# Performance work log

Hardware: AMD Instinct MI355X
Metric: run time of the kernel (lower is better)

The kernel has to match this reference:

```python
"""Hybrid bidirectional encoder block with parallel head groups (Hymba-style).

Each layer: RMSNorm -> one combined input projection whose columns are split
between two parallel mixer groups that read the same normalised input:
  * group A (512 ch, 8 channel groups): Conformer convolution module
    (GLU -> centred depthwise conv width 31 -> LayerNorm -> swish -> pointwise)
  * group B (8 heads x 64): 2-D neighbourhood attention on a (ROWS, 64) token
    grid, window min(8, ROWS) x 16 clamped at borders, per-head 2-D relative
    position bias.
Each group output gets a per-head RMSNorm and is multiplied by its own SiLU
gate path (Mamba-style widening), the groups are concatenated and sent through
one output projection, then added to the residual. A final RMSNorm follows.

Inputs: x (BATCH, SEQ, D_MODEL) float32 plus per-layer parameters stacked on a
leading DEPTH axis. Output: (BATCH, SEQ, D_MODEL).
"""
import jax, jax.numpy as jnp
from jax import lax

D_MODEL = 1024
BATCH = 2
SEQ = 8192
DEPTH = 1

D_MIX = D_MODEL
CONV_CH = D_MIX // 2
CONV_GROUPS = 8
N_HEADS = 8
HEAD_DIM = 64
ATT_CH = N_HEADS * HEAD_DIM
CONV_WIDTH = 31
GRID_W = 64
MAX_KH = 8
KW = 16
EPS = 1e-6
PROJ_OUT = 3 * CONV_CH + 4 * ATT_CH


def rms_norm(x, g):
    x32 = x.astype(jnp.float32)
    y = x32 * lax.rsqrt(jnp.mean(x32 * x32, axis=-1, keepdims=True) + EPS)
    return (y * g.astype(jnp.float32)).astype(x.dtype)


def layer_norm(x, g, b):
    x32 = x.astype(jnp.float32)
    mu = jnp.mean(x32, axis=-1, keepdims=True)
    var = jnp.mean(jnp.square(x32 - mu), axis=-1, keepdims=True)
    y = (x32 - mu) * lax.rsqrt(var + EPS)
    return (y * g.astype(jnp.float32) + b.astype(jnp.float32)).astype(x.dtype)


def grouped_rms_norm(y, g, n_groups):
    B, T, C = y.shape
    y32 = y.astype(jnp.float32).reshape(B, T, n_groups, C // n_groups)
    y32 = y32 * lax.rsqrt(jnp.mean(y32 * y32, axis=-1, keepdims=True) + EPS)
    return (y32.reshape(B, T, C) * g.astype(jnp.float32)).astype(y.dtype)


def conformer_conv(glu_a, glu_b, dw_w, dw_b, cln_g, cln_b, pw_w, pw_b):
    u = glu_a * jax.nn.sigmoid(glu_b)
    pad = CONV_WIDTH // 2
    u = lax.conv_general_dilated(
        u, dw_w[:, None, :].astype(u.dtype), window_strides=(1,),
        padding=[(pad, pad)], dimension_numbers=("NWC", "WIO", "NWC"),
        feature_group_count=u.shape[-1]) + dw_b
    u = layer_norm(u, cln_g, cln_b)
    u = jax.nn.silu(u)
    return u @ pw_w + pw_b


def neighbourhood_attention(q, k, v, rpb):
    B, T, _ = q.shape
    rows = T // GRID_W
    kh = min(MAX_KH, rows)

    def to_grid(t):
        return t.reshape(B, rows, GRID_W, N_HEADS, HEAD_DIM).transpose(0, 3, 1, 2, 4)

    qg, kg, vg = to_grid(q), to_grid(k), to_grid(v)
    scale = HEAD_DIM ** -0.5

    row_ids = jnp.arange(rows)
    row_start = jnp.clip(row_ids - kh // 2, 0, rows - kh)
    col_ids = jnp.arange(GRID_W)
    col_start = jnp.clip(col_ids - KW // 2, 0, GRID_W - KW)
    col_idx = col_start[:, None] + jnp.arange(KW)[None, :]
    col_rel = col_idx - col_ids[:, None] + (KW - 1)

    def one_row(args):
        r, rs = args
        q_row = lax.dynamic_index_in_dim(qg, r, axis=2, keepdims=False)
        k_rows = lax.dynamic_slice_in_dim(kg, rs, kh, axis=2)
        v_rows = lax.dynamic_slice_in_dim(vg, rs, kh, axis=2)
        k_win = k_rows[:, :, :, col_idx, :]
        v_win = v_rows[:, :, :, col_idx, :]
        s = jnp.einsum("bhwd,bhiwjd->bhwij", q_row, k_win).astype(jnp.float32) * scale
        row_rel = rs + jnp.arange(kh) - r + (MAX_KH - 1)
        bias = rpb[:, row_rel[:, None, None], col_rel[None, :, :]]
        s = s + bias.transpose(0, 2, 1, 3).astype(jnp.float32)[None]
        p = jax.nn.softmax(s.reshape(B, N_HEADS, GRID_W, kh * KW), axis=-1)
        p = p.reshape(B, N_HEADS, GRID_W, kh, KW).astype(v.dtype)
        return jnp.einsum("bhwij,bhiwjd->bhwd", p, v_win)

    out = lax.map(one_row, (row_ids, row_start))
    return out.transpose(1, 0, 3, 2, 4).reshape(B, T, ATT_CH)


def setup_inputs(seed: int = 0) -> dict:
    key = jax.random.key(seed)
    ks = jax.random.split(key, 16)
    f32 = jnp.float32
    nrm = lambda k, s: jax.random.normal(k, s, f32)
    return {
        "x": nrm(ks[0], (BATCH, SEQ, D_MODEL)),
        "ln_g": 1.0 + 0.01 * nrm(ks[1], (DEPTH, D_MODEL)),
        "w_in": nrm(ks[2], (DEPTH, D_MODEL, PROJ_OUT)) * D_MODEL ** -0.5,
        "b_in": 0.01 * nrm(ks[3], (DEPTH, PROJ_OUT)),
        "dw_w": nrm(ks[4], (DEPTH, CONV_WIDTH, CONV_CH)) * CONV_WIDTH ** -0.5,
        "dw_b": 0.01 * nrm(ks[5], (DEPTH, CONV_CH)),
        "cln_g": 1.0 + 0.01 * nrm(ks[6], (DEPTH, CONV_CH)),
        "cln_b": 0.01 * nrm(ks[7], (DEPTH, CONV_CH)),
        "pw_w": nrm(ks[8], (DEPTH, CONV_CH, CONV_CH)) * CONV_CH ** -0.5,
        "pw_b": 0.01 * nrm(ks[9], (DEPTH, CONV_CH)),
        "rpb": 0.02 * nrm(ks[10], (DEPTH, N_HEADS, 2 * MAX_KH - 1, 2 * KW - 1)),
        "gn_conv_g": 1.0 + 0.01 * nrm(ks[11], (DEPTH, CONV_CH)),
        "gn_att_g": 1.0 + 0.01 * nrm(ks[12], (DEPTH, ATT_CH)),
        "w_out": nrm(ks[13], (DEPTH, D_MIX, D_MODEL)) * D_MIX ** -0.5,
        "final_g": 1.0 + 0.01 * nrm(ks[14], (D_MODEL,)),
    }


def reference(x, ln_g, w_in, b_in, dw_w, dw_b, cln_g, cln_b, pw_w, pw_b, rpb,
              gn_conv_g, gn_att_g, w_out, final_g):
    h = x
    cuts = [CONV_CH, 2 * CONV_CH, 3 * CONV_CH, 3 * CONV_CH + ATT_CH,
            3 * CONV_CH + 2 * ATT_CH, 3 * CONV_CH + 3 * ATT_CH]
    for l in range(DEPTH):
        hn = rms_norm(h, ln_g[l])
        proj = hn @ w_in[l] + b_in[l]
        glu_a, glu_b, z_conv, q, k, v, z_att = jnp.split(proj, cuts, axis=-1)
        y_conv = conformer_conv(glu_a, glu_b, dw_w[l], dw_b[l], cln_g[l], cln_b[l],
                                pw_w[l], pw_b[l])
        y_att = neighbourhood_attention(q, k, v, rpb[l])
        y_conv = grouped_rms_norm(y_conv, gn_conv_g[l], CONV_GROUPS) * jax.nn.silu(z_conv)
        y_att = grouped_rms_norm(y_att, gn_att_g[l], N_HEADS) * jax.nn.silu(z_att)
        y = jnp.concatenate([y_conv, y_att], axis=-1)
        h = h + y @ w_out[l]
    return rms_norm(h, final_g)
```

## Files before the change

kernel.hip:

```cpp
#include <hip/hip_runtime.h>
#include <hip/hip_cooperative_groups.h>
#include <cstdio>
#include <cstdint>
namespace cg = cooperative_groups;
namespace pg8 {
#define PG8_LAS __attribute__((address_space(3)))
typedef unsigned short bf16_t;
typedef short bf16x8 __attribute__((ext_vector_type(8)));
typedef float f32x4 __attribute__((ext_vector_type(4)));
typedef unsigned u32x4 __attribute__((ext_vector_type(4)));
constexpr int BM = 256, BK = 64, HALF = 128, HTB = HALF * BK * 2  , STAGE_BYTES = 8 * HTB, NXCD = 8, WGM = 8;

__host__ __device__ __forceinline__ int lds_byte(int r, int c) { const int st = (r >> 4) * 2 + (c >> 5), rr = r & 15, cc = c & 31, ob = rr * 64 + cc * 2; return st * 1024 + (ob ^ (((ob >> 9) & 1) << 5)); }
__host__ __device__ __forceinline__ void stage_rc(int b, int& R, int& C) { const int st = b / 1024, sb = b % 1024, swz = sb ^ (((sb >> 9) & 1) << 5); R = (st >> 1) * 16 + swz / 64; C = (st & 1) * 32 + (swz % 64) / 2; }
__host__ __device__ __forceinline__ int perm32(int rho) { const int n = rho >> 4, i = rho & 15; return 8 * (i >> 2) + 4 * n + (i & 3); }

struct Unit { int pm, pn; };
struct Gemm { const bf16_t* A; const bf16_t* Bt; int M, N, K; };

struct StaticOrder {
    int nM, nN, nwg, G, c;
    __host__ __device__ void init(int M, int N, int G_, int c_) { nM = M / BM; nN = N / BM; nwg = nM * nN; G = G_; c = c_; }
    __host__ __device__ bool next(int i, Unit& u) const {
        const long L = (long)i * G + c; if (L >= nwg) return false;
        int wgid = (int)L; { const int q = nwg / NXCD, r = nwg % NXCD, xcd = wgid % NXCD, off = wgid / NXCD; wgid = (xcd < r ? xcd * (q + 1) : r * (q + 1) + (xcd - r) * q) + off; }
        const int nig = WGM * nN, gid = wgid / nig, fm = gid * WGM, gsz = (nM - fm) < WGM ? (nM - fm) : WGM;
        u.pm = fm + ((wgid % nig) % gsz); u.pn = (wgid % nig) / gsz; return true;
    }
    __device__ __forceinline__ void a_ready(const Unit&) const {}
    __device__ __forceinline__ void done(const Unit&) const {}
};

template <int REP> struct RepOrder : StaticOrder {
    __host__ __device__ bool next(int i, Unit& u) const {
        if constexpr (REP > 1) { const int per = (nwg - c + G - 1) / G; if (i >= per * REP) return false; i %= per; }
        return StaticOrder::next(i, u);
    }
};
__device__ __forceinline__ unsigned cvt_pk_bf16(float lo, float hi) { unsigned r; asm volatile("v_cvt_pk_bf16_f32 %0, %1, %2" : "=v"(r) : "v"(lo), "v"(hi)); return r; }

__device__ __forceinline__ float sigmoidf_(float v) { return __builtin_amdgcn_rcpf(1.0f + __expf(-v)); }
struct EpiIn {
    static constexpr bool PERM = true, AFTER_DRAIN = false;
    bf16_t* P; const float* bias; const float* rstd; size_t bufstride;
    __device__ __forceinline__ void operator()(const f32x4 (&acc)[2][2][4][2], const Unit& u, int wr, int wc, int fr, int fq) const {
        const int row0 = u.pm * BM + wr * 64 + fr;
        const int cb = u.pn * BM + wc * 32 + 8 * fq;
        f32x4 bv[2][2];
#pragma unroll
        for (int bj = 0; bj < 2; ++bj)
#pragma unroll
            for (int n = 0; n < 2; ++n) bv[bj][n] = *(const f32x4*)(bias + cb + bj * HALF + 4 * n);
        if (u.pn < 4) {
            bf16_t* base = P + (128 * u.pn + wc * 32 + 8 * fq);
#pragma unroll
            for (int ai = 0; ai < 2; ++ai)
#pragma unroll
                for (int m = 0; m < 4; ++m) {
                    const int row = row0 + ai * HALF + m * 16; const float rs = rstd[row];
                    f32x4 a0 = acc[ai][0][m][0] * rs + bv[0][0], a1 = acc[ai][0][m][1] * rs + bv[0][1];
                    f32x4 b0 = acc[ai][1][m][0] * rs + bv[1][0], b1 = acc[ai][1][m][1] * rs + bv[1][1];
#pragma unroll
                    for (int j = 0; j < 4; ++j) { a0[j] *= sigmoidf_(b0[j]); a1[j] *= sigmoidf_(b1[j]); }
                    u32x4 w; w.x = cvt_pk_bf16(a0[0], a0[1]); w.y = cvt_pk_bf16(a0[2], a0[3]); w.z = cvt_pk_bf16(a1[0], a1[1]); w.w = cvt_pk_bf16(a1[2], a1[3]);
                    *(u32x4*)(base + (size_t)row * 512) = w;
                }
        } else {
            const int t = (u.pn - 4) >> 1;
            bf16_t* base = P + (size_t)(t + 1) * bufstride + ((u.pn - 4) & 1) * 256 + wc * 32 + 8 * fq;
            const bool gate = (t == 0) || (t == 4); const float sc = (t == 1) ? 0.125f : 1.0f;
#pragma unroll
            for (int ai = 0; ai < 2; ++ai)
#pragma unroll
                for (int m = 0; m < 4; ++m) {
                    const int row = row0 + ai * HALF + m * 16; const float rs = rstd[row];
#pragma unroll
                    for (int bj = 0; bj < 2; ++bj) {
                        f32x4 v0 = acc[ai][bj][m][0] * rs + bv[bj][0], v1 = acc[ai][bj][m][1] * rs + bv[bj][1];
                        if (gate) {
#pragma unroll
                            for (int j = 0; j < 4; ++j) { v0[j] *= sigmoidf_(v0[j]); v1[j] *= sigmoidf_(v1[j]); }
                        }
                        v0 = v0 * sc; v1 = v1 * sc;
                        u32x4 w; w.x = cvt_pk_bf16(v0[0], v0[1]); w.y = cvt_pk_bf16(v0[2], v0[3]); w.z = cvt_pk_bf16(v1[0], v1[1]); w.w = cvt_pk_bf16(v1[2], v1[3]);
                        *(u32x4*)(base + (size_t)row * 512 + bj * HALF) = w;
                    }
                }
        }
    }
};
struct EpiOut {
    static constexpr bool PERM = true, AFTER_DRAIN = false;
    const float* x; float* out; float* sspart;
    __device__ __forceinline__ void operator()(const f32x4 (&acc)[2][2][4][2], const Unit& u, int wr, int wc, int fr, int fq) const {
        const int row0 = u.pm * BM + wr * 64 + fr;
        const int col0 = u.pn * BM + wc * 32 + 8 * fq;
#pragma unroll
        for (int ai = 0; ai < 2; ++ai)
#pragma unroll
            for (int m = 0; m < 4; ++m) {
                const int row = row0 + ai * HALF + m * 16; float ss = 0.f;
#pragma unroll
                for (int bj = 0; bj < 2; ++bj) {
                    const size_t off = (size_t)row * 1024 + col0 + bj * HALF;
                    const f32x4 x0 = *(const f32x4*)(x + off), x1 = *(const f32x4*)(x + off + 4);
                    const f32x4 h0 = x0 + acc[ai][bj][m][0], h1 = x1 + acc[ai][bj][m][1];
                    *(f32x4*)(out + off) = h0; *(f32x4*)(out + off + 4) = h1;
                    ss += (h0[0] * h0[0] + h0[1] * h0[1]) + (h0[2] * h0[2] + h0[3] * h0[3]) + (h1[0] * h1[0] + h1[1] * h1[1]) + (h1[2] * h1[2] + h1[3] * h1[3]);
                }
                ss += __shfl_xor(ss, 16); ss += __shfl_xor(ss, 32);
                if (fq == 0) sspart[(size_t)row * 16 + u.pn * 4 + wc] = ss;
            }
    }
};

template <class Epi, class Sched, bool ALIGN_EPI = false, bool SP2 = false>
__device__ __forceinline__ void gemm_phase(PG8_LAS unsigned char* lds, const Gemm g, const Sched& S, const Epi& E) {
    const int tid = threadIdx.x, wid = __builtin_amdgcn_readfirstlane(tid >> 6), lane = tid & 63, wr = wid >> 2, wc = wid & 3, fr = lane & 15, fq = lane >> 4;
    const int K = g.K, nt = K / BK;
    unsigned voffA[2], voffB[2];
#pragma unroll
    for (int i = 0; i < 2; ++i) { int R, C; stage_rc(tid * 16 + i * 8192, R, C); const int Rb = Epi::PERM ? ((R & ~31) + perm32(R & 31)) : R;
        voffA[i] = (unsigned)(R * K + C) * 2u; voffB[i] = (unsigned)(Rb * K + C) * 2u; }
    const size_t kstep = (size_t)(BK * 2);
    const size_t hstep = (size_t)HALF * K * 2;
    const size_t tstep = 2 * hstep;
    const unsigned ldsw = (unsigned)wid * 1024u;
    const int aoff = lds_byte(wr * 64 + fr, fq * 8), boff = lds_byte(wc * 32 + fr, fq * 8);
#define PG8_SA(b, h) (((b) * 2 + (h)) * HTB)
#define PG8_SB(b, h) ((4 + (b) * 2 + (h)) * HTB)
#define PG8_STAGE(bufoff, gbase, voff) do { _Pragma("unroll") for (int _i = 0; _i < 2; ++_i) \
        __builtin_amdgcn_global_load_lds((const unsigned*)((const char*)(gbase) + (voff)[_i]), (PG8_LAS unsigned*)(lds + (bufoff) + ldsw + _i * 8192), 16, 0, 0); } while (0)
#define PG8_LDA(dst, b, h) do { _Pragma("unroll") for (int m = 0; m < 4; ++m) _Pragma("unroll") for (int k = 0; k < 2; ++k) dst[m][k] = *(const PG8_LAS bf16x8*)(lds + PG8_SA(b, h) + aoff + m * 2048 + k * 1024); } while (0)
#define PG8_LDB(dst, b, h) do { _Pragma("unroll") for (int n = 0; n < 2; ++n) _Pragma("unroll") for (int k = 0; k < 2; ++k) dst[n][k] = *(const PG8_LAS bf16x8*)(lds + PG8_SB(b, h) + boff + n * 2048 + k * 1024); } while (0)
#define PG8_MMA(ai, bj, At, Bt) do { __builtin_amdgcn_s_setprio(1); _Pragma("unroll") for (int m = 0; m < 4; ++m) _Pragma("unroll") for (int n = 0; n < 2; ++n) _Pragma("unroll") for (int k = 0; k < 2; ++k) \
        acc[ai][bj][m][n] = __builtin_amdgcn_mfma_f32_16x16x32_bf16(Bt[n][k], At[m][k], acc[ai][bj][m][n], 0, 0, 0); __builtin_amdgcn_s_setprio(0); } while (0)
#define PG8_WAIT_V(n) asm volatile("s_waitcnt vmcnt(" #n ")" ::: "memory")
#define PG8_WAIT_L(n) asm volatile("s_waitcnt lgkmcnt(" #n ")" ::: "memory")
#define PG8_BAR __builtin_amdgcn_s_barrier()
#define PG8_SCHED __builtin_amdgcn_sched_barrier(0)
    Unit cur, nxt; int ui = 0;
    if (!S.next(0, cur)) return;
    f32x4 acc[2][2][4][2];
#pragma unroll
    for (int a = 0; a < 2; ++a)
#pragma unroll
        for (int b = 0; b < 2; ++b)
#pragma unroll
            for (int m = 0; m < 4; ++m)
#pragma unroll
                for (int n = 0; n < 2; ++n) acc[a][b][m][n] = (f32x4){0.f, 0.f, 0.f, 0.f};
    bf16x8 At[4][2], B0[2][2], B1[2][2];
    const char* cA = (const char*)g.A + (size_t)cur.pm * tstep; const char* cB = (const char*)g.Bt + (size_t)cur.pn * tstep;
    S.a_ready(cur);
    if constexpr (SP2) {
        PG8_STAGE(PG8_SB(0, 0), cB, voffB); PG8_STAGE(PG8_SB(0, 1), cB + hstep, voffB); PG8_STAGE(PG8_SA(0, 0), cA, voffA); PG8_STAGE(PG8_SA(0, 1), cA + hstep, voffA);
        if (wr == 1) PG8_BAR;
        PG8_WAIT_V(2); PG8_BAR;
        PG8_STAGE(PG8_SB(1, 0), cB + kstep, voffB); PG8_STAGE(PG8_SA(1, 0), cA + kstep, voffA); PG8_STAGE(PG8_SB(1, 1), cB + hstep + kstep, voffB);
        PG8_WAIT_V(6); PG8_BAR;
    } else {
        PG8_STAGE(PG8_SB(0, 0), cB, voffB); PG8_STAGE(PG8_SA(0, 0), cA, voffA); PG8_STAGE(PG8_SB(0, 1), cB + hstep, voffB); PG8_STAGE(PG8_SA(0, 1), cA + hstep, voffA);
        if (wr == 1) PG8_BAR;
        PG8_WAIT_V(4); PG8_BAR;
        PG8_STAGE(PG8_SB(1, 0), cB + kstep, voffB); PG8_STAGE(PG8_SA(1, 0), cA + kstep, voffA); PG8_STAGE(PG8_SB(1, 1), cB + hstep + kstep, voffB);
        PG8_WAIT_V(6); PG8_BAR;
    }
    for (;;) {
        const bool has_next = S.next(ui + 1, nxt);
        const char* nA = has_next ? (const char*)g.A + (size_t)nxt.pm * tstep : cA; const char* nB = has_next ? (const char*)g.Bt + (size_t)nxt.pn * tstep : cB;
        for (int t = 0; t < nt; t += 2) {
            const bool last = (t == nt - 2);
            const char* a1 = cA + (size_t)(t + 1) * kstep;
            const char* a2 = last ? nA : cA + (size_t)(t + 2) * kstep; const char* b2 = last ? nB : cB + (size_t)(t + 2) * kstep;
            const char* a3 = a2 + kstep; const char* b3 = b2 + kstep;
            if (last && has_next) S.a_ready(nxt);
            if constexpr (SP2) {
            PG8_LDB(B0, 0, 0); PG8_LDB(B1, 0, 1); PG8_SCHED; PG8_LDA(At, 0, 0); PG8_STAGE(PG8_SA(1, 1), a1 + hstep, voffA);
            PG8_WAIT_V(8); PG8_WAIT_L(0); PG8_BAR; PG8_MMA(0, 0, At, B0); PG8_MMA(0, 1, At, B1); PG8_BAR; PG8_SCHED;
            PG8_LDA(At, 0, 1); PG8_STAGE(PG8_SB(0, 0), b2, voffB); PG8_STAGE(PG8_SB(0, 1), b2 + hstep, voffB); PG8_STAGE(PG8_SA(0, 0), a2, voffA);
            PG8_WAIT_V(8); PG8_WAIT_L(0); PG8_BAR; PG8_MMA(1, 0, At, B0); PG8_MMA(1, 1, At, B1); PG8_BAR; PG8_SCHED;
            PG8_LDB(B0, 1, 0); PG8_LDB(B1, 1, 1); PG8_SCHED; PG8_LDA(At, 1, 0); PG8_STAGE(PG8_SA(0, 1), a2 + hstep, voffA);
            PG8_WAIT_V(8); PG8_WAIT_L(0); PG8_BAR; PG8_MMA(0, 0, At, B0); PG8_MMA(0, 1, At, B1); PG8_BAR; PG8_SCHED;
            PG8_LDA(At, 1, 1); PG8_STAGE(PG8_SB(1, 0), b3, voffB); PG8_STAGE(PG8_SB(1, 1), b3 + hstep, voffB); PG8_STAGE(PG8_SA(1, 0), a3, voffA);
            PG8_WAIT_V(8); PG8_WAIT_L(0); PG8_BAR; PG8_MMA(1, 0, At, B0); PG8_MMA(1, 1, At, B1); PG8_BAR; PG8_SCHED;
            } else {
            PG8_LDB(B0, 0, 0); PG8_SCHED; PG8_LDA(At, 0, 0); PG8_STAGE(PG8_SA(1, 1), a1 + hstep, voffA);
            PG8_WAIT_L(8); PG8_BAR; PG8_WAIT_L(0); PG8_MMA(0, 0, At, B0); PG8_BAR; PG8_SCHED;
            PG8_LDB(B1, 0, 1); PG8_STAGE(PG8_SB(0, 0), b2, voffB);
            PG8_BAR; PG8_WAIT_L(0); PG8_MMA(0, 1, At, B1); PG8_BAR;
            PG8_LDA(At, 0, 1); PG8_STAGE(PG8_SA(0, 0), a2, voffA);
            PG8_BAR; PG8_WAIT_L(0); PG8_MMA(1, 0, At, B0); PG8_BAR; PG8_SCHED;
            PG8_STAGE(PG8_SB(0, 1), b2 + hstep, voffB);
            PG8_WAIT_V(6); PG8_BAR; PG8_MMA(1, 1, At, B1); PG8_BAR;
            PG8_LDB(B0, 1, 0); PG8_SCHED; PG8_LDA(At, 1, 0); PG8_STAGE(PG8_SA(0, 1), a2 + hstep, voffA);
            PG8_WAIT_L(8); PG8_BAR; PG8_WAIT_L(0); PG8_MMA(0, 0, At, B0); PG8_BAR; PG8_SCHED;
            PG8_LDB(B1, 1, 1); PG8_STAGE(PG8_SB(1, 0), b3, voffB);
            PG8_BAR; PG8_WAIT_L(0); PG8_MMA(0, 1, At, B1); PG8_BAR;
            PG8_LDA(At, 1, 1); PG8_STAGE(PG8_SA(1, 0), a3, voffA);
            PG8_BAR; PG8_WAIT_L(0); PG8_MMA(1, 0, At, B0); PG8_BAR; PG8_SCHED;
            PG8_STAGE(PG8_SB(1, 1), b3 + hstep, voffB);
            PG8_WAIT_V(6); PG8_BAR; PG8_MMA(1, 1, At, B1); PG8_BAR;
            }
        }
        if constexpr (ALIGN_EPI) { if (wr == 0) PG8_BAR; }
        if constexpr (!Epi::AFTER_DRAIN) { E(acc, cur, wr, wc, fr, fq); S.done(cur); }
        if (!has_next) break;
#pragma unroll
        for (int a = 0; a < 2; ++a)
#pragma unroll
            for (int b = 0; b < 2; ++b)
#pragma unroll
                for (int m = 0; m < 4; ++m)
#pragma unroll
                    for (int n = 0; n < 2; ++n) acc[a][b][m][n] = (f32x4){0.f, 0.f, 0.f, 0.f};
        cur = nxt; cA = nA; cB = nB; ++ui;
        if constexpr (ALIGN_EPI) { if (wr == 1) PG8_BAR; }
    }
    PG8_WAIT_V(0);
    if constexpr (!ALIGN_EPI) { if (wr == 0) PG8_BAR; }
    PG8_BAR;
    if constexpr (Epi::AFTER_DRAIN) { E.fused(acc, cur, wr, wc, fr, fq, lds, wid, lane); S.done(cur); }
#undef PG8_SA
#undef PG8_SB
#undef PG8_STAGE
#undef PG8_LDA
#undef PG8_LDB
#undef PG8_MMA
#undef PG8_WAIT_V
#undef PG8_WAIT_L
#undef PG8_BAR
#undef PG8_SCHED
}
}

#ifndef MK_LAUNCHES
#define MK_LAUNCHES 1
#endif
#ifndef REP_P0
#define REP_P0 1
#endif
#ifndef REP_P1
#define REP_P1 1
#endif
#ifndef REP_P3
#define REP_P3 1
#endif
typedef unsigned short bf16;
typedef short bf16x8 __attribute__((ext_vector_type(8)));
typedef short s16x4 __attribute__((ext_vector_type(4)));
typedef float f32x4 __attribute__((ext_vector_type(4)));
typedef float f32x16 __attribute__((ext_vector_type(16)));
typedef unsigned u32x4 __attribute__((ext_vector_type(4)));
typedef unsigned u32x2 __attribute__((ext_vector_type(2)));
#define LASX __attribute__((address_space(3)))

constexpr int BATCH = 2, SEQ = 8192, D = 1024, M = BATCH * SEQ, NPROJ = 3584;
constexpr float EPS = 1e-6f;
constexpr size_t MiB = 1u << 20;
constexpr size_t WS_WIN = 1 * MiB, WS_WOUT = 9 * MiB, WS_PW = 11 * MiB, WS_BIAS = 12 * MiB, WS_RSTD = 12 * MiB + 65536, WS_SSP = 13 * MiB;
constexpr size_t WS_XB = 16 * MiB, WS_P = 48 * MiB, WS_Y = 144 * MiB, WS_END = 176 * MiB;
constexpr size_t PBUF = (size_t)M * 512;
constexpr int LDS_BYTES = 147456;
constexpr int NTHREADS = 512, NWAVES = 8;

__device__ __forceinline__ float bf_lo(unsigned u) { return __builtin_bit_cast(float, u << 16); }
__device__ __forceinline__ float bf_hi(unsigned u) { return __builtin_bit_cast(float, u & 0xffff0000u); }
__device__ __forceinline__ unsigned pkbf(float lo, float hi) { unsigned r; asm("v_cvt_pk_bf16_f32 %0, %1, %2" : "=v"(r) : "v"(lo), "v"(hi)); return r; }
__device__ __forceinline__ float wave_sum(float v) {
#pragma unroll
    for (int o = 1; o < 64; o <<= 1) v += __shfl_xor(v, o);
    return v;
}
#define LDS_WAIT() asm volatile("s_waitcnt lgkmcnt(0)" ::: "memory")

__device__ __forceinline__ int colmap(int n) {
    if (n >= 1024) return n;
    if (n < 512) return 256 * (n >> 7) + (n & 127);
    n -= 512; return 256 * (n >> 7) + 128 + (n & 127);
}
__device__ __forceinline__ void transpose_item(const float* __restrict__ W, const float* __restrict__ g, int K, int N, bf16* WT, bool remap, float* scr, int item, int lane) {
    const int nblk = N / 32, kb = item / nblk, nb = item % nblk, k0 = 64 * kb, n0 = 32 * nb;
#pragma unroll 8
    for (int i = 0; i < 32; ++i) { const int kk = 2 * i + (lane >> 5); float v = W[(size_t)(k0 + kk) * N + n0 + (lane & 31)]; if (g) v *= g[k0 + kk]; scr[kk * 33 + (lane & 31)] = v; }
    LDS_WAIT();
    const int c = lane & 7; const int row_off = remap ? colmap(n0) : n0;
#pragma unroll
    for (int j = 0; j < 4; ++j) { const int n = (lane >> 3) + 8 * j; const float* s = scr + (8 * c) * 33 + n;
        u32x4 o; o.x = pkbf(s[0 * 33], s[1 * 33]); o.y = pkbf(s[2 * 33], s[3 * 33]); o.z = pkbf(s[4 * 33], s[5 * 33]); o.w = pkbf(s[6 * 33], s[7 * 33]);
        *(u32x4*)(WT + (size_t)(row_off + n) * K + k0 + 8 * c) = o; }
    LDS_WAIT();
}

struct Args { const float* in[15]; float* out; unsigned char* ws; int ph_lo, ph_hi; int pad0, pad1; };

__device__ __forceinline__ void p0_prologue(unsigned char* lds, const Args& a, int G) {
    const int tid = threadIdx.x, lane = tid & 63, wave = tid >> 6;
    const float* x = a.in[0]; const float* ln_g = a.in[1]; const float* w_in = a.in[2]; const float* b_in = a.in[3];
    const float* pw_w = a.in[8]; const float* w_out = a.in[13];
    bf16* Wt_in = (bf16*)(a.ws + WS_WIN); bf16* Wt_out = (bf16*)(a.ws + WS_WOUT); bf16* Wt_pw = (bf16*)(a.ws + WS_PW);
    float* biasp = (float*)(a.ws + WS_BIAS); float* rstd = (float*)(a.ws + WS_RSTD); bf16* XB = (bf16*)(a.ws + WS_XB);
    float* scr = (float*)(lds + wave * 16384);
    const int gw = blockIdx.x * NWAVES + wave, NGW = G * NWAVES;
    constexpr int I_IN = (D / 64) * (NPROJ / 32), I_OUT = (D / 64) * (D / 32), I_PW = (512 / 64) * (512 / 32);
    for (int it = gw; it < I_IN + I_OUT + I_PW; it += NGW) {
        int r = it;
        if (r < I_IN) { transpose_item(w_in, ln_g, D, NPROJ, Wt_in, true, scr, r, lane); continue; } r -= I_IN;
        if (r < I_OUT) { transpose_item(w_out, nullptr, D, D, Wt_out, false, scr, r, lane); continue; } r -= I_OUT;
        transpose_item(pw_w, nullptr, 512, 512, Wt_pw, false, scr, r, lane);
    }
    for (int n = blockIdx.x * NTHREADS + tid; n < NPROJ; n += G * NTHREADS) biasp[colmap(n)] = b_in[n];
    for (int m = gw; m < M; m += NGW) {
        const f32x4* xr = (const f32x4*)(x + (size_t)m * D) + lane;
        f32x4 v[4]; float s = 0.f;
#pragma unroll
        for (int j = 0; j < 4; ++j) { v[j] = xr[64 * j]; s += (v[j].x * v[j].x + v[j].y * v[j].y) + (v[j].z * v[j].z + v[j].w * v[j].w); }
        s = wave_sum(s);
        if (lane == 0) rstd[m] = 1.0f / sqrtf(s * (1.0f / D) + EPS);
        u32x2* o8 = (u32x2*)(XB + (size_t)m * D) + lane;
#pragma unroll
        for (int j = 0; j < 4; ++j) { u32x2 o; o.x = pkbf(v[j].x, v[j].y); o.y = pkbf(v[j].z, v[j].w); o8[64 * j] = o; }
    }
}

constexpr int CV_W_PITCH = 144, CV_W_BYTES = 512 * CV_W_PITCH;
constexpr int CV_VN_OFF = CV_W_BYTES, CV_VN_PITCH = 1040;
static_assert(CV_VN_OFF + 32 * CV_VN_PITCH <= LDS_BYTES && 62 * 1024 <= CV_W_BYTES, "conv LDS map");

__device__ __forceinline__ void conv_unit(unsigned char* lds, int unit, const bf16* __restrict__ U, const bf16* __restrict__ ZC, const float* __restrict__ dw_w, const float* __restrict__ dw_b,
                                          const float* __restrict__ cln_g, const float* __restrict__ cln_b, const bf16* __restrict__ pw_t, const float* __restrict__ pw_b,
                                          const float* __restrict__ gn_g, bf16* __restrict__ Y) {
    const int tid = threadIdx.x, lane = tid & 63, w = tid >> 6;
    const int b = unit >> 8, tok0 = (unit & 255) * 32;
    const size_t rowbase = (size_t)b * SEQ;
    for (int idx = tid; idx < 62 * 64; idx += NTHREADS) {
        const int row = idx >> 6, ch = idx & 63, t = tok0 - 15 + row;
        u32x4 v = {0u, 0u, 0u, 0u};
        if (t >= 0 && t < SEQ) v = *(const u32x4*)(U + (rowbase + t) * 512 + ch * 8);
        *(u32x4*)(lds + row * 1024 + ch * 16) = v;
    }
    const int cp = tid & 255, th = tid >> 8;
    float w0[31], w1[31];
#pragma unroll
    for (int j = 0; j < 31; ++j) { const float2 ww = *(const float2*)(dw_w + j * 512 + 2 * cp); w0[j] = ww.x; w1[j] = ww.y; }
    float a0[16], a1[16];
    { const float2 bb = *(const float2*)(dw_b + 2 * cp);
#pragma unroll
      for (int o = 0; o < 16; ++o) { a0[o] = bb.x; a1[o] = bb.y; } }
    __syncthreads();
#pragma unroll
    for (int i = 0; i < 46; ++i) {
        const unsigned uu = *(const unsigned*)(lds + (16 * th + i) * 1024 + cp * 4);
        const float u0 = bf_lo(uu), u1 = bf_hi(uu);
#pragma unroll
        for (int j = 0; j < 31; ++j) { const int o = i - j; if (o >= 0 && o < 16) { a0[o] = fmaf(w0[j], u0, a0[o]); a1[o] = fmaf(w1[j], u1, a1[o]); } }
        if ((i & 7) == 7) __builtin_amdgcn_sched_barrier(0);
    }
#pragma unroll
    for (int o = 0; o < 16; ++o) *(unsigned*)(lds + CV_VN_OFF + (16 * th + o) * CV_VN_PITCH + cp * 4) = pkbf(a0[o], a1[o]);
    __syncthreads();
    u32x4 wreg[8];
    const int wrow = tid >> 3, wch = tid & 7;
#define CV_LOADW(kc) do { unsigned wo_ = (unsigned)(wrow * 1024 + wch * 16 + (kc) * 128); asm volatile("" : "+v"(wo_)); \
        _Pragma("unroll") for (int i = 0; i < 8; ++i) wreg[i] = *(const u32x4*)((const unsigned char*)pw_t + (wo_ + (unsigned)i * 65536u)); } while (0)
#define CV_STOREW() do { _Pragma("unroll") for (int i = 0; i < 8; ++i) *(u32x4*)(lds + (wrow + 64 * i) * CV_W_PITCH + wch * 16) = wreg[i]; } while (0)
    CV_LOADW(0);
    {
        const f32x4 g0 = *(const f32x4*)(cln_g + 8 * lane), g1 = *(const f32x4*)(cln_g + 8 * lane + 4);
        const f32x4 c0 = *(const f32x4*)(cln_b + 8 * lane), c1 = *(const f32x4*)(cln_b + 8 * lane + 4);
#pragma unroll
        for (int tt = 0; tt < 4; ++tt) {
            unsigned char* p = lds + CV_VN_OFF + (4 * w + tt) * CV_VN_PITCH + lane * 16;
            const u32x4 raw = *(const u32x4*)p;
            float v[8] = {bf_lo(raw.x), bf_hi(raw.x), bf_lo(raw.y), bf_hi(raw.y), bf_lo(raw.z), bf_hi(raw.z), bf_lo(raw.w), bf_hi(raw.w)};
            float s = 0.f;
#pragma unroll
            for (int e = 0; e < 8; ++e) s += v[e];
            const float mean = wave_sum(s) * (1.0f / 512.0f);
            float q = 0.f;
#pragma unroll
            for (int e = 0; e < 8; ++e) { v[e] -= mean; q += v[e] * v[e]; }
            const float rstd = 1.0f / sqrtf(wave_sum(q) * (1.0f / 512.0f) + EPS);
            const float gg[8] = {g0[0], g0[1], g0[2], g0[3], g1[0], g1[1], g1[2], g1[3]};
            const float cc[8] = {c0[0], c0[1], c0[2], c0[3], c1[0], c1[1], c1[2], c1[3]};
#pragma unroll
            for (int e = 0; e < 8; ++e) { const float n = v[e] * rstd * gg[e] + cc[e]; v[e] = n * pg8::sigmoidf_(n); }
            u32x4 o; o.x = pkbf(v[0], v[1]); o.y = pkbf(v[2], v[3]); o.z = pkbf(v[4], v[5]); o.w = pkbf(v[6], v[7]);
            *(u32x4*)p = o;
        }
    }
    CV_STOREW();
    __syncthreads();
    const int r32 = lane & 31, h2 = lane >> 5;
    f32x16 acc[2];
#pragma unroll
    for (int a = 0; a < 2; ++a)
#pragma unroll
        for (int e = 0; e < 16; ++e) acc[a][e] = 0.f;
    for (int kc = 0; kc < 8; ++kc) {
        if (kc < 7) CV_LOADW(kc + 1);
#pragma unroll
        for (int s = 0; s < 4; ++s) {
            const bf16x8 bfr = *(const bf16x8*)(lds + CV_VN_OFF + r32 * CV_VN_PITCH + (kc * 64 + s * 16 + 8 * h2) * 2);
#pragma unroll
            for (int a = 0; a < 2; ++a) {
                const bf16x8 afr = *(const bf16x8*)(lds + (64 * w + 32 * a + r32) * CV_W_PITCH + (s * 16 + 8 * h2) * 2);
                acc[a] = __builtin_amdgcn_mfma_f32_32x32x16_bf16(afr, bfr, acc[a], 0, 0, 0);
            }
        }
        __syncthreads();
        if (kc < 7) { CV_STOREW(); __syncthreads(); }
    }
#undef CV_LOADW
#undef CV_STOREW
    const size_t row = rowbase + tok0 + r32;
    float ss = 0.f;
#pragma unroll
    for (int a = 0; a < 2; ++a)
#pragma unroll
        for (int rg = 0; rg < 4; ++rg) {
            const f32x4 pb = *(const f32x4*)(pw_b + 64 * w + 32 * a + 8 * rg + 4 * h2);
#pragma unroll
            for (int j = 0; j < 4; ++j) { const float v = acc[a][4 * rg + j] + pb[j]; acc[a][4 * rg + j] = v; ss += v * v; }
        }
    ss += __shfl_xor(ss, 32);
    const float rstd = 1.0f / sqrtf(ss * (1.0f / 64.0f) + EPS);
#pragma unroll
    for (int a = 0; a < 2; ++a)
#pragma unroll
        for (int rg = 0; rg < 4; ++rg) {
            const int oc0 = 64 * w + 32 * a + 8 * rg + 4 * h2;
            const f32x4 g = *(const f32x4*)(gn_g + oc0);
            const u32x2 z = *(const u32x2*)(ZC + row * 512 + oc0);
            u32x2 o;
            o.x = pkbf(acc[a][4 * rg + 0] * rstd * g[0] * bf_lo(z.x), acc[a][4 * rg + 1] * rstd * g[1] * bf_hi(z.x));
            o.y = pkbf(acc[a][4 * rg + 2] * rstd * g[2] * bf_lo(z.y), acc[a][4 * rg + 3] * rstd * g[3] * bf_hi(z.y));
            *(u32x2*)(Y + row * 1024 + oc0) = o;
        }
}

constexpr int AT_RPB_OFF = 2 * 8 * 64 * 128;
static_assert(AT_RPB_OFF + 2 * 465 * 4 <= LDS_BYTES - 16, "attention LDS map");
__device__ __forceinline__ s16x4 vtr(const unsigned char* p) {
    typedef short v4i16_t __attribute__((ext_vector_type(4)));
    return __builtin_bit_cast(s16x4, __builtin_amdgcn_ds_read_tr16_b64_v4i16((LASX v4i16_t*)p));
}
__device__ __forceinline__ void attn_unit(unsigned char* lds, int unit, const bf16* __restrict__ Q, const bf16* __restrict__ K, const bf16* __restrict__ V, const bf16* __restrict__ ZA,
                                          const float* __restrict__ rpb, const float* __restrict__ gn_g, bf16* __restrict__ Y) {
    const int tid = threadIdx.x, lane = tid & 63, w = tid >> 6;
    const int b = unit >> 9, hp = (unit >> 7) & 3, r = unit & 127;
    const int rs = min(max(r - 4, 0), 120);
    const size_t rowbase = (size_t)b * SEQ;
    for (int idx = tid; idx < 8192; idx += NTHREADS) {
        const int tr = idx >> 4, c16 = idx & 15, i = tr >> 6, tok = tr & 63, head = c16 >> 3, ch = c16 & 7;
        const u32x4 v = *(const u32x4*)(V + (rowbase + (size_t)(rs + i) * 64 + tok) * 512 + hp * 128 + c16 * 8);
        *(u32x4*)(lds + head * 65536 + tr * 128 + (((ch >> 1) ^ ((tok >> 1) & 3)) << 5) + ((ch & 1) << 4)) = v;
    }
    for (int idx = tid; idx < 930; idx += NTHREADS) ((float*)(lds + AT_RPB_OFF))[idx] = rpb[hp * 930 + idx];
    __syncthreads();
    const int hl = w >> 2, c = w & 3, h = 2 * hp + hl;
    const int wc0 = (c == 0) ? 0 : (c == 1) ? 8 : (c == 2) ? 24 : 32;
    const int l16 = lane & 15, g = lane >> 4;
    const size_t tq = rowbase + (size_t)r * 64 + 16 * c + l16;
    const bf16x8 qf0 = *(const bf16x8*)(Q + tq * 512 + h * 64 + 8 * g), qf1 = *(const bf16x8*)(Q + tq * 512 + h * 64 + 32 + 8 * g);
    f32x4 st[8][2];
#pragma unroll
    for (int i = 0; i < 8; ++i)
#pragma unroll
        for (int hh = 0; hh < 2; ++hh) {
            const bf16* kp = K + (rowbase + (size_t)(rs + i) * 64 + wc0 + 16 * hh + l16) * 512 + h * 64 + 8 * g;
            const bf16x8 k0 = *(const bf16x8*)kp, k1 = *(const bf16x8*)(kp + 32);
            f32x4 z = {0.f, 0.f, 0.f, 0.f};
            z = __builtin_amdgcn_mfma_f32_16x16x32_bf16(k0, qf0, z, 0, 0, 0);
            z = __builtin_amdgcn_mfma_f32_16x16x32_bf16(k1, qf1, z, 0, 0, 0);
            st[i][hh] = z;
        }
    const int wq = 16 * c + l16, cs = min(max(wq - 8, 0), 48);
    const float* tbl = (const float*)(lds + AT_RPB_OFF) + hl * 465;
    float mx = -1e30f;
#pragma unroll
    for (int i = 0; i < 8; ++i) {
        const int rowoff = (rs + i - r + 7) * 31 - wq + 15;
#pragma unroll
        for (int hh = 0; hh < 2; ++hh)
#pragma unroll
            for (int j = 0; j < 4; ++j) {
                const int kc = wc0 + 16 * hh + 4 * g + j;
                const bool inw = (kc >= cs) && (kc < cs + 16);
                const float bias = tbl[inw ? rowoff + kc : 0];
                const float s = inw ? st[i][hh][j] + bias : -1e30f;
                st[i][hh][j] = s; mx = fmaxf(mx, s);
            }
    }
    mx = fmaxf(mx, __shfl_xor(mx, 16)); mx = fmaxf(mx, __shfl_xor(mx, 32));
    float sum = 0.f;
#pragma unroll
    for (int i = 0; i < 8; ++i)
#pragma unroll
        for (int hh = 0; hh < 2; ++hh)
#pragma unroll
            for (int j = 0; j < 4; ++j) { const float p = __builtin_amdgcn_exp2f((st[i][hh][j] - mx) * 1.4426950408889634f); st[i][hh][j] = p; sum += p; }
    sum += __shfl_xor(sum, 16); sum += __shfl_xor(sum, 32);
    const unsigned char* vb = lds + hl * 65536;
    const int qq = l16 >> 2, pp = l16 & 3;
    const int key0 = wc0 + 4 * g + qq, sw = (key0 >> 1) & 3;
    f32x4 o[4];
#pragma unroll
    for (int ht = 0; ht < 4; ++ht) o[ht] = (f32x4){0.f, 0.f, 0.f, 0.f};
#pragma unroll
    for (int i = 0; i < 8; ++i) {
        u32x4 pw; pw.x = pkbf(st[i][0][0], st[i][0][1]); pw.y = pkbf(st[i][0][2], st[i][0][3]); pw.z = pkbf(st[i][1][0], st[i][1][1]); pw.w = pkbf(st[i][1][2], st[i][1][3]);
        const bf16x8 pf = __builtin_bit_cast(bf16x8, pw);
#pragma unroll
        for (int ht = 0; ht < 4; ++ht) {
            const unsigned char* a0 = vb + (i * 64 + key0) * 128 + ((ht ^ sw) << 5) + 8 * pp;
            const s16x4 lo = vtr(a0), hi = vtr(a0 + 16 * 128);
            const bf16x8 vf = __builtin_shufflevector(lo, hi, 0, 1, 2, 3, 4, 5, 6, 7);
            o[ht] = __builtin_amdgcn_mfma_f32_16x16x32_bf16(vf, pf, o[ht], 0, 0, 0);
        }
    }
    const float inv = 1.0f / sum;
    float ss = 0.f;
#pragma unroll
    for (int ht = 0; ht < 4; ++ht)
#pragma unroll
        for (int j = 0; j < 4; ++j) { const float v = o[ht][j] * inv; o[ht][j] = v; ss += v * v; }
    ss += __shfl_xor(ss, 16); ss += __shfl_xor(ss, 32);
    const float rstd = 1.0f / sqrtf(ss * (1.0f / 64.0f) + EPS);
#pragma unroll
    for (int ht = 0; ht < 4; ++ht) {
        const int ch = h * 64 + 16 * ht + 4 * g;
        const f32x4 gg = *(const f32x4*)(gn_g + ch);
        const u32x2 z = *(const u32x2*)(ZA + tq * 512 + ch);
        u32x2 ov;
        ov.x = pkbf(o[ht][0] * rstd * gg[0] * bf_lo(z.x), o[ht][1] * rstd * gg[1] * bf_hi(z.x));
        ov.y = pkbf(o[ht][2] * rstd * gg[2] * bf_lo(z.y), o[ht][3] * rstd * gg[3] * bf_hi(z.y));
        *(u32x2*)(Y + tq * 1024 + 512 + ch) = ov;
    }
    __syncthreads();
}

#define LAS __attribute__((address_space(3)))
#define XB_TMO      128
#define XB_XCNT(j)  (256  + 64 * (j))
#define XB_XSUB(j)  (1280 + 64 * (j))
#define XB_XGEN(j)  (2304 + 64 * (j))
#define XB_TOP      3328
#define XB_TOPGEN   3392
#define XCD_BAR_WORDS 3456
#define XB_SPIN_CAP (1u << 18)

__device__ __forceinline__ unsigned xb_ld(unsigned* p)              { return __hip_atomic_load(p, __ATOMIC_RELAXED, __HIP_MEMORY_SCOPE_AGENT); }
__device__ __forceinline__ unsigned xb_add(unsigned* p, unsigned v) { return __hip_atomic_fetch_add(p, v, __ATOMIC_RELAXED, __HIP_MEMORY_SCOPE_AGENT); }
__device__ __forceinline__ unsigned xb_xcc_id() { return (unsigned)__builtin_amdgcn_s_getreg((3 << 11) | 20) & 0xFu; }
#define XB_SPIN(cond, bar) do { unsigned _sp = 0; while (cond) { __builtin_amdgcn_s_sleep(1); \
    if ((++_sp & 255u) == 0u) { if (xb_ld(&(bar)[XB_TMO])) break; if (_sp > XB_SPIN_CAP) { atomicAdd(&(bar)[XB_TMO], 1u); break; } } } } while (0)

struct XcdBarrier {
    unsigned* bar; unsigned x;
    volatile LAS unsigned* st;
};

__device__ __forceinline__ XcdBarrier xcd_barrier_post(unsigned* bar, volatile LAS unsigned* st) {
    XcdBarrier b; b.bar = bar; b.x = xb_xcc_id(); b.st = st;
    if (threadIdx.x == 0) (void)xb_add(&bar[XB_XCNT(b.x)], 1u);
    return b;
}
__device__ __forceinline__ void xcd_barrier_complete(unsigned* bar, unsigned x, unsigned& nloc, unsigned& nx) {
    const unsigned G = gridDim.x * gridDim.y * gridDim.z;
    unsigned sum, cnt, mine, sp = 0u;
    for (;;) {
        sum = 0u; cnt = 0u; mine = 0u;
#pragma unroll
        for (unsigned j = 0; j < 16; ++j) { const unsigned c = xb_ld(&bar[XB_XCNT(j)]); sum += c; cnt += (c > 0u) ? 1u : 0u; mine = (j == x) ? c : mine; }
        if (sum == G) break;
        __builtin_amdgcn_s_sleep(1);
        if ((++sp & 255u) == 0u) { if (xb_ld(&bar[XB_TMO])) break; if (sp > XB_SPIN_CAP) { atomicAdd(&bar[XB_TMO], 1u); break; } }
    }
    nloc = mine > 0u ? mine : 1u; nx = cnt > 0u ? cnt : 1u;
}

__device__ __forceinline__ void xcd_barrier(const XcdBarrier& b) {
    asm volatile("s_waitcnt vmcnt(0)" ::: "memory");
    __syncthreads();
    if (threadIdx.x == 0) {
        unsigned* bar = b.bar;
        __builtin_amdgcn_s_waitcnt(0);
        unsigned nloc = b.st[0], nx = b.st[1];
        if (nloc == 0u) { xcd_barrier_complete(bar, b.x, nloc, nx); b.st[0] = nloc; b.st[1] = nx; }
        const unsigned old = xb_add(&bar[XB_XSUB(b.x)], 1u);
        const unsigned gen = old / nloc;
        if (old + 1u == (gen + 1u) * nloc) {
            __builtin_amdgcn_fence(__ATOMIC_RELEASE, "agent");
            asm volatile("s_waitcnt vmcnt(0)" ::: "memory");
            const unsigned og = xb_add(&bar[XB_TOP], 1u);
            const unsigned tg = og / nx;
            if (og + 1u == (tg + 1u) * nx) xb_add(&bar[XB_TOPGEN], 1u);
            else XB_SPIN(xb_ld(&bar[XB_TOPGEN]) == tg, bar);
            __builtin_amdgcn_fence(__ATOMIC_ACQUIRE, "agent");
            xb_add(&bar[XB_XGEN(b.x)], 1u);
            asm volatile("s_waitcnt vmcnt(0)" ::: "memory");
        } else {
            XB_SPIN(xb_ld(&bar[XB_XGEN(b.x)]) == gen, bar);
            __builtin_amdgcn_fence(__ATOMIC_ACQUIRE, "agent");
            asm volatile("s_waitcnt vmcnt(0)" ::: "memory");
        }
    }
    __syncthreads();
}

__global__ void __launch_bounds__(NTHREADS, 2) fwd_mega(Args a) {
    extern __shared__ __attribute__((aligned(16))) unsigned char lds[];
    cg::grid_group grid = cg::this_grid();
    volatile LAS unsigned* bst = (volatile LAS unsigned*)((LAS unsigned char*)lds + LDS_BYTES - 16);
    if (threadIdx.x < 4) bst[threadIdx.x] = 0u;
    __syncthreads();
    XcdBarrier bar = xcd_barrier_post((unsigned*)a.ws, bst);
    const int G = gridDim.x, tid = threadIdx.x, lane = tid & 63, wave = tid >> 6;
    const int lo = a.ph_lo, hi = a.ph_hi;
    unsigned char* ws = a.ws;
    bf16* P = (bf16*)(ws + WS_P); bf16* Yb = (bf16*)(ws + WS_Y);
#define IN(k) (lo <= (k) && (k) < hi)
#define SEAM(k) do { if (IN(k) && IN((k) + 1)) { if (lo < 0) grid.sync(); xcd_barrier(bar); } } while (0)
#ifndef SKIP_P0
    if (IN(0)) p0_prologue(lds, a, G);
#if REP_P0 > 1
    if (IN(0)) p0_prologue(lds, a, G);
#endif
#endif
    SEAM(0);
#ifndef SKIP_P1
    if (IN(1)) {
        pg8::Gemm g{(const pg8::bf16_t*)(ws + WS_XB), (const pg8::bf16_t*)(ws + WS_WIN), M, NPROJ, D};
        pg8::RepOrder<REP_P1> S; S.init(M, NPROJ, G, (int)blockIdx.x);
        pg8::EpiIn E{(pg8::bf16_t*)P, (const float*)(ws + WS_BIAS), (const float*)(ws + WS_RSTD), PBUF};
        pg8::gemm_phase<pg8::EpiIn, pg8::RepOrder<REP_P1>, true, true>((PG8_LAS unsigned char*)lds, g, S, E);
    }
#endif
    SEAM(1);
    if (IN(2)) {
        const int vcu = (G % 8 == 0) ? (int)(blockIdx.x % 8) * (G / 8) + (int)blockIdx.x / 8 : (int)blockIdx.x;
#ifndef REP_CONV
#define REP_CONV 1
#endif
#ifndef REP_ATTN
#define REP_ATTN 1
#endif
        for (int u = vcu; u < 512 + 1024; u += G) {
#ifndef SKIP_CONV
            if (u < 512) conv_unit(lds, u, P, P + PBUF, a.in[4], a.in[5], a.in[6], a.in[7], (const bf16*)(ws + WS_PW), a.in[9], a.in[11], Yb);
#endif
#ifndef SKIP_ATTN
            if (u >= 512) attn_unit(lds, u - 512, P + 2 * PBUF, P + 3 * PBUF, P + 4 * PBUF, P + 5 * PBUF, a.in[10], a.in[12], Yb);
#endif
        }
    }
    SEAM(2);
#ifndef SKIP_P3
    if (IN(3)) {
        pg8::Gemm g{(const pg8::bf16_t*)Yb, (const pg8::bf16_t*)(ws + WS_WOUT), M, D, D};
        pg8::RepOrder<REP_P3> S; S.init(M, D, G, (int)blockIdx.x);
        pg8::EpiOut E{a.in[0], a.out, (float*)(ws + WS_SSP)};
        pg8::gemm_phase<pg8::EpiOut, pg8::RepOrder<REP_P3>, true, true>((PG8_LAS unsigned char*)lds, g, S, E);
    }
#endif
    SEAM(3);
    if (IN(4)) {
        const float* ssp = (const float*)(ws + WS_SSP); const float* fg = a.in[14];
        f32x4 gv[4];
#pragma unroll
        for (int j = 0; j < 4; ++j) gv[j] = *((const f32x4*)fg + lane + 64 * j);
        for (int m = blockIdx.x * NWAVES + wave; m < M; m += G * NWAVES) {
            float s = (lane < 16) ? ssp[(size_t)m * 16 + lane] : 0.f;
            s = wave_sum(s);
            const float rstd = 1.0f / sqrtf(s * (1.0f / D) + EPS);
            f32x4* o = (f32x4*)(a.out + (size_t)m * D) + lane;
#pragma unroll
            for (int j = 0; j < 4; ++j) { f32x4 v = o[64 * j]; v = v * rstd * gv[j]; o[64 * j] = v; }
        }
    }
#undef IN
#undef SEAM
}

extern "C" void kernel_launch(void* const* d_in, const int* in_sizes, int n_in, void* d_out, int out_size, void* d_ws, size_t ws_size, hipStream_t stream) {
    static int grid = 0;
    if (grid == 0) {
        if (n_in != 15 || in_sizes[0] != M * D || out_size != M * D || ws_size < WS_END) { fprintf(stderr, "kernel_launch: unexpected shapes (n_in %d, in0 %d, out %d, ws %zu)\n", n_in, n_in > 0 ? in_sizes[0] : -1, out_size, ws_size); grid = -1; return; }
        int dev = 0, cus = 0, per_cu = 0;
        hipGetDevice(&dev);
        hipDeviceGetAttribute(&cus, hipDeviceAttributeMultiprocessorCount, dev);
        if (hipFuncSetAttribute((const void*)fwd_mega, hipFuncAttributeMaxDynamicSharedMemorySize, LDS_BYTES) != hipSuccess) { fprintf(stderr, "kernel_launch: hipFuncSetAttribute failed\n"); grid = -1; return; }
        if (hipOccupancyMaxActiveBlocksPerMultiprocessor(&per_cu, (const void*)fwd_mega, NTHREADS, LDS_BYTES) != hipSuccess || per_cu < 1) { fprintf(stderr, "kernel_launch: occupancy query says %d blocks per CU\n", per_cu); per_cu = 1; }
        (void)hipGetLastError();
        grid = cus * per_cu;
    }
    if (grid < 0) return;
    if (hipMemsetAsync(d_ws, 0, 16384, stream) != hipSuccess) { fprintf(stderr, "kernel_launch: hipMemsetAsync failed\n"); return; }
    Args a{};
    for (int i = 0; i < 15; ++i) a.in[i] = (const float*)d_in[i];
    a.out = (float*)d_out; a.ws = (unsigned char*)d_ws;
#if MK_LAUNCHES == 1
    a.ph_lo = 0; a.ph_hi = 5;
    void* args[] = {&a};
    hipError_t e = hipLaunchCooperativeKernel((const void*)fwd_mega, dim3(grid), dim3(NTHREADS), args, LDS_BYTES, stream);
    if (e != hipSuccess) fprintf(stderr, "kernel_launch: cooperative launch failed: %s (grid %d)\n", hipGetErrorString(e), grid);
#else
    for (int k = 0; k < 5; ++k) {
        a.ph_lo = k; a.ph_hi = k + 1;
        hipLaunchKernelGGL(fwd_mega, dim3(grid), dim3(NTHREADS), LDS_BYTES, stream, a);
    }
#endif
}
```

Before: 454.7 us.

## Stream pointwise conv weights from global in MFMA fragment layout, batch halo loads

The pointwise weight transpose now writes a fragment-ordered layout, so conv_unit loads MFMA A-operands straight from global memory into registers with double buffering. This drops the LDS weight staging and the per-chunk __syncthreads. Halo and V-tile loads are batched into registers before the LDS stores to raise memory-level parallelism. The conv and attention unit loops are split into separate loops, with optional REP duplicates under macros. Costs are higher register pressure and repeated global/L2 reads of the weights per unit.

```diff
diff --git a/kernel.hip b/kernel.hip
--- a/kernel.hip
+++ b/kernel.hip
@@ -279,16 +279,19 @@
     if (n < 512) return 256 * (n >> 7) + (n & 127);
     n -= 512; return 256 * (n >> 7) + 128 + (n & 127);
 }
-__device__ __forceinline__ void transpose_item(const float* __restrict__ W, const float* __restrict__ g, int K, int N, bf16* WT, bool remap, float* scr, int item, int lane) {
+__device__ __forceinline__ void transpose_item(const float* __restrict__ W, const float* __restrict__ g, int K, int N, bf16* WT, int mode, float* scr, int item, int lane) {
     const int nblk = N / 32, kb = item / nblk, nb = item % nblk, k0 = 64 * kb, n0 = 32 * nb;
 #pragma unroll 8
     for (int i = 0; i < 32; ++i) { const int kk = 2 * i + (lane >> 5); float v = W[(size_t)(k0 + kk) * N + n0 + (lane & 31)]; if (g) v *= g[k0 + kk]; scr[kk * 33 + (lane & 31)] = v; }
     LDS_WAIT();
-    const int c = lane & 7; const int row_off = remap ? colmap(n0) : n0;
+    const int c = lane & 7; const int row_off = (mode == 1) ? colmap(n0) : n0;
 #pragma unroll
     for (int j = 0; j < 4; ++j) { const int n = (lane >> 3) + 8 * j; const float* s = scr + (8 * c) * 33 + n;
         u32x4 o; o.x = pkbf(s[0 * 33], s[1 * 33]); o.y = pkbf(s[2 * 33], s[3 * 33]); o.z = pkbf(s[4 * 33], s[5 * 33]); o.w = pkbf(s[6 * 33], s[7 * 33]);
-        *(u32x4*)(WT + (size_t)(row_off + n) * K + k0 + 8 * c) = o; }
+        if (mode == 2) {
+            const int k8 = (k0 >> 3) + c, T = nb, ks = k8 >> 1, ln = n + 32 * (k8 & 1);
+            *(u32x4*)(WT + ((size_t)(T * (K >> 4) + ks) * 64 + ln) * 8) = o;
+        } else *(u32x4*)(WT + (size_t)(row_off + n) * K + k0 + 8 * c) = o; }
     LDS_WAIT();
 }
 
@@ -305,9 +308,9 @@
     constexpr int I_IN = (D / 64) * (NPROJ / 32), I_OUT = (D / 64) * (D / 32), I_PW = (512 / 64) * (512 / 32);
     for (int it = gw; it < I_IN + I_OUT + I_PW; it += NGW) {
         int r = it;
-        if (r < I_IN) { transpose_item(w_in, ln_g, D, NPROJ, Wt_in, true, scr, r, lane); continue; } r -= I_IN;
-        if (r < I_OUT) { transpose_item(w_out, nullptr, D, D, Wt_out, false, scr, r, lane); continue; } r -= I_OUT;
-        transpose_item(pw_w, nullptr, 512, 512, Wt_pw, false, scr, r, lane);
+        if (r < I_IN) { transpose_item(w_in, ln_g, D, NPROJ, Wt_in, 1, scr, r, lane); continue; } r -= I_IN;
+        if (r < I_OUT) { transpose_item(w_out, nullptr, D, D, Wt_out, 0, scr, r, lane); continue; } r -= I_OUT;
+        transpose_item(pw_w, nullptr, 512, 512, Wt_pw, 2, scr, r, lane);
     }
     for (int n = blockIdx.x * NTHREADS + tid; n < NPROJ; n += G * NTHREADS) biasp[colmap(n)] = b_in[n];
     for (int m = gw; m < M; m += NGW) {
@@ -333,11 +336,17 @@
     const int tid = threadIdx.x, lane = tid & 63, w = tid >> 6;
     const int b = unit >> 8, tok0 = (unit & 255) * 32;
     const size_t rowbase = (size_t)b * SEQ;
-    for (int idx = tid; idx < 62 * 64; idx += NTHREADS) {
-        const int row = idx >> 6, ch = idx & 63, t = tok0 - 15 + row;
-        u32x4 v = {0u, 0u, 0u, 0u};
-        if (t >= 0 && t < SEQ) v = *(const u32x4*)(U + (rowbase + t) * 512 + ch * 8);
-        *(u32x4*)(lds + row * 1024 + ch * 16) = v;
+    {
+        u32x4 hv[8];
+#pragma unroll
+        for (int i = 0; i < 8; ++i) {
+            const int idx = tid + i * NTHREADS, row = idx >> 6, ch = idx & 63, t = tok0 - 15 + row;
+            const int tc = min(max(t, 0), SEQ - 1);
+            hv[i] = *(const u32x4*)(U + (rowbase + tc) * 512 + ch * 8);
+            if (t < 0 || t >= SEQ) hv[i] = (u32x4){0u, 0u, 0u, 0u};
+        }
+#pragma unroll
+        for (int i = 0; i < 8; ++i) { const int idx = tid + i * NTHREADS, row = idx >> 6, ch = idx & 63; if (row < 62) *(u32x4*)(lds + row * 1024 + ch * 16) = hv[i]; }
     }
     const int cp = tid & 255, th = tid >> 8;
     float w0[31], w1[31];
@@ -359,12 +368,6 @@
 #pragma unroll
     for (int o = 0; o < 16; ++o) *(unsigned*)(lds + CV_VN_OFF + (16 * th + o) * CV_VN_PITCH + cp * 4) = pkbf(a0[o], a1[o]);
     __syncthreads();
-    u32x4 wreg[8];
-    const int wrow = tid >> 3, wch = tid & 7;
-#define CV_LOADW(kc) do { unsigned wo_ = (unsigned)(wrow * 1024 + wch * 16 + (kc) * 128); asm volatile("" : "+v"(wo_)); \
-        _Pragma("unroll") for (int i = 0; i < 8; ++i) wreg[i] = *(const u32x4*)((const unsigned char*)pw_t + (wo_ + (unsigned)i * 65536u)); } while (0)
-#define CV_STOREW() do { _Pragma("unroll") for (int i = 0; i < 8; ++i) *(u32x4*)(lds + (wrow + 64 * i) * CV_W_PITCH + wch * 16) = wreg[i]; } while (0)
-    CV_LOADW(0);
     {
         const f32x4 g0 = *(const f32x4*)(cln_g + 8 * lane), g1 = *(const f32x4*)(cln_g + 8 * lane + 4);
         const f32x4 c0 = *(const f32x4*)(cln_b + 8 * lane), c1 = *(const f32x4*)(cln_b + 8 * lane + 4);
@@ -389,7 +392,6 @@
             *(u32x4*)p = o;
         }
     }
-    CV_STOREW();
     __syncthreads();
     const int r32 = lane & 31, h2 = lane >> 5;
     f32x16 acc[2];
@@ -397,22 +399,28 @@
     for (int a = 0; a < 2; ++a)
 #pragma unroll
         for (int e = 0; e < 16; ++e) acc[a][e] = 0.f;
-    for (int kc = 0; kc < 8; ++kc) {
-        if (kc < 7) CV_LOADW(kc + 1);
-#pragma unroll
-        for (int s = 0; s < 4; ++s) {
-            const bf16x8 bfr = *(const bf16x8*)(lds + CV_VN_OFF + r32 * CV_VN_PITCH + (kc * 64 + s * 16 + 8 * h2) * 2);
-#pragma unroll
-            for (int a = 0; a < 2; ++a) {
-                const bf16x8 afr = *(const bf16x8*)(lds + (64 * w + 32 * a + r32) * CV_W_PITCH + (s * 16 + 8 * h2) * 2);
-                acc[a] = __builtin_amdgcn_mfma_f32_32x32x16_bf16(afr, bfr, acc[a], 0, 0, 0);
-            }
-        }
-        __syncthreads();
-        if (kc < 7) { CV_STOREW(); __syncthreads(); }
-    }
-#undef CV_LOADW
-#undef CV_STOREW
+    {
+        const unsigned char* wp0 = (const unsigned char*)pw_t + (size_t)(2 * w) * 32768 + lane * 16;
+        const unsigned char* wp1 = wp0 + 32768;
+        const unsigned char* bp = lds + CV_VN_OFF + r32 * CV_VN_PITCH + 16 * h2;
+        u32x4 wA[8], wB[8];
+#define CV_LD(dst, off) do { _Pragma("unroll") for (int ss = 0; ss < 4; ++ss) { dst[2 * ss] = *(const u32x4*)(wp0 + (off) + ss * 1024); dst[2 * ss + 1] = *(const u32x4*)(wp1 + (off) + ss * 1024); } } while (0)
+#define CV_MM(src, off) do { _Pragma("unroll") for (int ss = 0; ss < 4; ++ss) { const bf16x8 bfr = *(const bf16x8*)(bp + (off) + ss * 32); \
+            acc[0] = __builtin_amdgcn_mfma_f32_32x32x16_bf16(__builtin_bit_cast(bf16x8, src[2 * ss]), bfr, acc[0], 0, 0, 0); \
+            acc[1] = __builtin_amdgcn_mfma_f32_32x32x16_bf16(__builtin_bit_cast(bf16x8, src[2 * ss + 1]), bfr, acc[1], 0, 0, 0); } } while (0)
+        CV_LD(wA, 0);
+#pragma unroll 1
+        for (int g2 = 0; g2 < 4; ++g2) {
+            CV_LD(wB, 4096);
+            CV_MM(wA, 0);
+            wp0 += 8192; wp1 += 8192;
+            if (g2 < 3) CV_LD(wA, 0);
+            CV_MM(wB, 128);
+            bp += 256;
+        }
+#undef CV_LD
+#undef CV_MM
+    }
     const size_t row = rowbase + tok0 + r32;
     float ss = 0.f;
 #pragma unroll
@@ -437,6 +445,7 @@
             o.y = pkbf(acc[a][4 * rg + 2] * rstd * g[2] * bf_lo(z.y), acc[a][4 * rg + 3] * rstd * g[3] * bf_hi(z.y));
             *(u32x2*)(Y + row * 1024 + oc0) = o;
         }
+    __syncthreads();
 }
 
 constexpr int AT_RPB_OFF = 2 * 8 * 64 * 128;
@@ -451,10 +460,19 @@
     const int b = unit >> 9, hp = (unit >> 7) & 3, r = unit & 127;
     const int rs = min(max(r - 4, 0), 120);
     const size_t rowbase = (size_t)b * SEQ;
-    for (int idx = tid; idx < 8192; idx += NTHREADS) {
-        const int tr = idx >> 4, c16 = idx & 15, i = tr >> 6, tok = tr & 63, head = c16 >> 3, ch = c16 & 7;
-        const u32x4 v = *(const u32x4*)(V + (rowbase + (size_t)(rs + i) * 64 + tok) * 512 + hp * 128 + c16 * 8);
-        *(u32x4*)(lds + head * 65536 + tr * 128 + (((ch >> 1) ^ ((tok >> 1) & 3)) << 5) + ((ch & 1) << 4)) = v;
+#pragma unroll
+    for (int hb = 0; hb < 2; ++hb) {
+        u32x4 vv[8];
+#pragma unroll
+        for (int k = 0; k < 8; ++k) {
+            const int idx = tid + (hb * 8 + k) * NTHREADS, tr = idx >> 4, c16 = idx & 15, i = tr >> 6, tok = tr & 63;
+            vv[k] = *(const u32x4*)(V + (rowbase + (size_t)(rs + i) * 64 + tok) * 512 + hp * 128 + c16 * 8);
+        }
+#pragma unroll
+        for (int k = 0; k < 8; ++k) {
+            const int idx = tid + (hb * 8 + k) * NTHREADS, tr = idx >> 4, c16 = idx & 15, tok = tr & 63, head = c16 >> 3, ch = c16 & 7;
+            *(u32x4*)(lds + head * 65536 + tr * 128 + (((ch >> 1) ^ ((tok >> 1) & 3)) << 5) + ((ch & 1) << 4)) = vv[k];
+        }
     }
     for (int idx = tid; idx < 930; idx += NTHREADS) ((float*)(lds + AT_RPB_OFF))[idx] = rpb[hp * 930 + idx];
     __syncthreads();
@@ -646,14 +664,22 @@
 #ifndef REP_ATTN
 #define REP_ATTN 1
 #endif
-        for (int u = vcu; u < 512 + 1024; u += G) {
 #ifndef SKIP_CONV
-            if (u < 512) conv_unit(lds, u, P, P + PBUF, a.in[4], a.in[5], a.in[6], a.in[7], (const bf16*)(ws + WS_PW), a.in[9], a.in[11], Yb);
+        for (int u = vcu; u < 512; u += G) {
+            conv_unit(lds, u, P, P + PBUF, a.in[4], a.in[5], a.in[6], a.in[7], (const bf16*)(ws + WS_PW), a.in[9], a.in[11], Yb);
+#if REP_CONV > 1
+            conv_unit(lds, u, P, P + PBUF, a.in[4], a.in[5], a.in[6], a.in[7], (const bf16*)(ws + WS_PW), a.in[9], a.in[11], Yb);
+#endif
+        }
 #endif
 #ifndef SKIP_ATTN
-            if (u >= 512) attn_unit(lds, u - 512, P + 2 * PBUF, P + 3 * PBUF, P + 4 * PBUF, P + 5 * PBUF, a.in[10], a.in[12], Yb);
-#endif
-        }
+        for (int u = vcu; u < 1024; u += G) {
+            attn_unit(lds, u, P + 2 * PBUF, P + 3 * PBUF, P + 4 * PBUF, P + 5 * PBUF, a.in[10], a.in[12], Yb);
+#if REP_ATTN > 1
+            attn_unit(lds, u, P + 2 * PBUF, P + 3 * PBUF, P + 4 * PBUF, P + 5 * PBUF, a.in[10], a.in[12], Yb);
+#endif
+        }
+#endif
     }
     SEAM(2);
 #ifndef SKIP_P3
```

Measured after the change: 433.5 us. -4.7%, faster.
